# Kernel tuning notes

Measured on AMD Instinct MI355X. Metric: run time of the kernel, lower is better.

## Reference

```python
"""One layer of a bidirectional hybrid encoder trunk with parallel head groups (Hymba-style).

Inputs:
  x  (BATCH, SEQ, D_MODEL) float32 : residual stream
  p  (DEPTH, BATCH, SEQ, 256) float32 : per-layer input embeddings
  plus per-layer parameters stacked on a leading DEPTH axis, a shared T5 relative-bias table
  and the final RMSNorm gain.
Output:
  (BATCH, SEQ, D_MODEL) float32

Per layer:
  u = RMSNorm(h); one combined input projection u @ w_in whose columns are partitioned into
  head group A (global GQA, per-head RMS-normalised q/k, 2-D axial rotary over the token grid,
  swept in 128-query blocks) and head group B (windowed GQA, |i-j| <= 128, learned per-head
  sink logit, T5 bucketed relative bias, banded 128-blocks). Outputs of both groups are
  concatenated over heads and sent through one output projection; residual add.
  Then RMSNorm -> squared-ReLU MLP (4*D_MODEL) -> residual add.
  Then per-layer embedding: RMSNorm(p[i] @ W_ple) * sigmoid(RMSNorm(h) @ W_gate) added to h.
Final RMSNorm.
"""
import math
import jax, jax.numpy as jnp
from jax import lax

D_MODEL = 2048
BATCH = 2
SEQ = 4096
DEPTH = 1

HEAD_DIM = 128
D_MIX = D_MODEL
N_HEADS_A = 8
N_KV_A = 2
N_HEADS_B = 8
N_KV_B = 2
D_FF = 4 * D_MODEL
D_PLE = 256
GRID_W = 64
BLOCK_Q = 128
WINDOW = 128
N_BUCKETS = 32
MAX_DISTANCE = 128
ROPE_THETA = 10000.0
EPS = 1e-6
NEG_INF = -1e30

Q_A = N_HEADS_A * HEAD_DIM
KV_A = N_KV_A * HEAD_DIM
Q_B = N_HEADS_B * HEAD_DIM
KV_B = N_KV_B * HEAD_DIM
D_IN_PROJ = Q_A + 2 * KV_A + Q_B + 2 * KV_B


def rmsnorm(x, g):
    xf = x.astype(jnp.float32)
    y = xf * lax.rsqrt(jnp.mean(xf * xf, axis=-1, keepdims=True) + EPS)
    return (y * g.astype(jnp.float32)).astype(x.dtype)


def axial_rope_tables(seq):
    rows = seq // GRID_W
    row = jnp.repeat(jnp.arange(rows, dtype=jnp.int32), GRID_W)
    col = jnp.tile(jnp.arange(GRID_W, dtype=jnp.int32), rows)
    half = HEAD_DIM // 2
    inv_freq = ROPE_THETA ** (-jnp.arange(0, half, 2, dtype=jnp.float32) / half)
    ang_r = row.astype(jnp.float32)[:, None] * inv_freq
    ang_c = col.astype(jnp.float32)[:, None] * inv_freq
    return jnp.cos(ang_r), jnp.sin(ang_r), jnp.cos(ang_c), jnp.sin(ang_c)


def _rotate(x, cos, sin):
    x1, x2 = x[..., : x.shape[-1] // 2], x[..., x.shape[-1] // 2:]
    return jnp.concatenate([x1 * cos - x2 * sin, x2 * cos + x1 * sin], axis=-1)


def apply_axial_rope(x, tabs):
    cr, sr, cc, sc = tabs
    xf = x.astype(jnp.float32)
    half = HEAD_DIM // 2
    out = jnp.concatenate([_rotate(xf[..., :half], cr, sr), _rotate(xf[..., half:], cc, sc)], axis=-1)
    return out.astype(x.dtype)


def global_axial_attention(q, k, v, g_q, g_k, tabs):
    B, S, H, D = q.shape
    KV = k.shape[2]
    G = H // KV
    nb = S // BLOCK_Q
    q = apply_axial_rope(rmsnorm(q, g_q).transpose(0, 2, 1, 3), tabs)
    k = apply_axial_rope(rmsnorm(k, g_k).transpose(0, 2, 1, 3), tabs)
    v = v.transpose(0, 2, 1, 3)
    qb = q.reshape(B, KV, G, nb, BLOCK_Q, D).transpose(3, 0, 1, 2, 4, 5)
    scale = D ** -0.5

    def attend(q_blk):
        s = jnp.einsum('bkgqd,bksd->bkgqs', q_blk, k, preferred_element_type=jnp.float32) * scale
        pr = jax.nn.softmax(s, axis=-1)
        return jnp.einsum('bkgqs,bksd->bkgqd', pr.astype(v.dtype), v)

    o = lax.map(attend, qb)
    return o.transpose(1, 0, 4, 2, 3, 5).reshape(B, S, H * D)


def t5_bucket(rel):
    nb = N_BUCKETS // 2
    ret = jnp.where(rel > 0, nb, 0)
    n = jnp.abs(rel)
    max_exact = nb // 2
    nf = jnp.maximum(n, 1).astype(jnp.float32)
    large = max_exact + (jnp.log(nf / max_exact) / math.log(MAX_DISTANCE / max_exact)
                         * (nb - max_exact)).astype(jnp.int32)
    large = jnp.minimum(large, nb - 1)
    return ret + jnp.where(n < max_exact, n, large)


def window_sink_attention(q, k, v, rel_bias_table, sink):
    B, S, H, D = q.shape
    KV = k.shape[2]
    G = H // KV
    nb = S // BLOCK_Q
    Q = BLOCK_Q
    q = q.transpose(0, 2, 1, 3).reshape(B, KV, G, nb, Q, D)
    pad = ((0, 0), (0, 0), (Q, Q), (0, 0))
    kp = jnp.pad(k.transpose(0, 2, 1, 3), pad).reshape(B, KV, nb + 2, Q, D)
    vp = jnp.pad(v.transpose(0, 2, 1, 3), pad).reshape(B, KV, nb + 2, Q, D)
    kband = jnp.concatenate([kp[:, :, :-2], kp[:, :, 1:-1], kp[:, :, 2:]], axis=3)
    vband = jnp.concatenate([vp[:, :, :-2], vp[:, :, 1:-1], vp[:, :, 2:]], axis=3)
    s = jnp.einsum('bkgnqd,bknjd->bkgnqj', q, kband,
                   preferred_element_type=jnp.float32) * (D ** -0.5)
    r = jnp.arange(Q, dtype=jnp.int32)
    j = jnp.arange(3 * Q, dtype=jnp.int32)
    rel = (j[None, :] - Q) - r[:, None]
    bias = rel_bias_table[t5_bucket(rel)].astype(jnp.float32)
    bias = bias.transpose(2, 0, 1).reshape(KV, G, 1, Q, 3 * Q)
    kabs = jnp.arange(nb, dtype=jnp.int32)[:, None] * Q + j[None, :] - Q
    in_range = (kabs >= 0) & (kabs < S)
    mask = (jnp.abs(rel) <= WINDOW)[None, :, :] & in_range[:, None, :]
    s = jnp.where(mask, s + bias, NEG_INF)
    sink_col = jnp.broadcast_to(sink.astype(jnp.float32).reshape(1, KV, G, 1, 1, 1),
                                s.shape[:-1] + (1,))
    pr = jax.nn.softmax(jnp.concatenate([s, sink_col], axis=-1), axis=-1)[..., :-1]
    o = jnp.einsum('bkgnqj,bknjd->bkgnqd', pr.astype(vband.dtype), vband)
    return o.transpose(0, 3, 4, 1, 2, 5).reshape(B, S, H * D)


def setup_inputs(seed: int = 0) -> dict:
    key = jax.random.key(seed)
    ks = jax.random.split(key, 20)
    f32 = jnp.float32

    def nrm(k, shape, scale):
        return jax.random.normal(k, shape, f32) * scale

    def gain(k, shape):
        return 1.0 + 0.02 * jax.random.normal(k, shape, f32)

    return {
        "x": nrm(ks[0], (BATCH, SEQ, D_MODEL), 1.0),
        "p": nrm(ks[1], (DEPTH, BATCH, SEQ, D_PLE), 1.0),
        "attn_norm_g": gain(ks[2], (DEPTH, D_MODEL)),
        "w_in": nrm(ks[3], (DEPTH, D_MODEL, D_IN_PROJ), D_MODEL ** -0.5),
        "q_norm_g": gain(ks[4], (DEPTH, HEAD_DIM)),
        "k_norm_g": gain(ks[5], (DEPTH, HEAD_DIM)),
        "sink_logits": nrm(ks[6], (DEPTH, N_HEADS_B), 1.0),
        "w_out": nrm(ks[7], (DEPTH, D_MIX, D_MODEL), D_MIX ** -0.5),
        "mlp_norm_g": gain(ks[8], (DEPTH, D_MODEL)),
        "w_up": nrm(ks[9], (DEPTH, D_MODEL, D_FF), D_MODEL ** -0.5),
        "w_down": nrm(ks[10], (DEPTH, D_FF, D_MODEL), D_FF ** -0.5),
        "ple_w": nrm(ks[11], (DEPTH, D_PLE, D_MODEL), D_PLE ** -0.5),
        "ple_norm_g": gain(ks[12], (DEPTH, D_MODEL)),
        "gate_norm_g": gain(ks[13], (DEPTH, D_MODEL)),
        "w_gate": nrm(ks[14], (DEPTH, D_MODEL, D_MODEL), D_MODEL ** -0.5),
        "rel_bias_table": nrm(ks[15], (N_BUCKETS, N_HEADS_B), 0.5),
        "final_norm_g": gain(ks[16], (D_MODEL,)),
    }


def reference(x, p, attn_norm_g, w_in, q_norm_g, k_norm_g, sink_logits, w_out,
              mlp_norm_g, w_up, w_down, ple_w, ple_norm_g, gate_norm_g, w_gate,
              rel_bias_table, final_norm_g):
    B, S, _ = x.shape
    tabs = axial_rope_tables(S)
    splits = [Q_A, Q_A + KV_A, Q_A + 2 * KV_A, Q_A + 2 * KV_A + Q_B, Q_A + 2 * KV_A + Q_B + KV_B]
    h = x
    for i in range(DEPTH):
        u = rmsnorm(h, attn_norm_g[i])
        proj = u @ w_in[i]
        qa, ka, va, qb, kb, vb = jnp.split(proj, splits, axis=-1)
        oa = global_axial_attention(
            qa.reshape(B, S, N_HEADS_A, HEAD_DIM), ka.reshape(B, S, N_KV_A, HEAD_DIM),
            va.reshape(B, S, N_KV_A, HEAD_DIM), q_norm_g[i], k_norm_g[i], tabs)
        ob = window_sink_attention(
            qb.reshape(B, S, N_HEADS_B, HEAD_DIM), kb.reshape(B, S, N_KV_B, HEAD_DIM),
            vb.reshape(B, S, N_KV_B, HEAD_DIM), rel_bias_table, sink_logits[i])
        h = h + jnp.concatenate([oa, ob], axis=-1) @ w_out[i]
        m = rmsnorm(h, mlp_norm_g[i])
        h = h + jnp.square(jax.nn.relu(m @ w_up[i])) @ w_down[i]
        e = rmsnorm(p[i] @ ple_w[i], ple_norm_g[i])
        gate = jax.nn.sigmoid(rmsnorm(h, gate_norm_g[i]) @ w_gate[i])
        h = h + gate * e
    return rmsnorm(h, final_norm_g)
```

## Files before the change

### kernel.hip

```cpp
#include <hip/hip_runtime.h>
#include <hip/hip_cooperative_groups.h>
#include <hip/hip_bf16.h>
#include <cstdio>
#include <cstdint>
#include <cmath>
namespace cg = cooperative_groups;
namespace pg8 {
#define PG8_LAS __attribute__((address_space(3)))
typedef unsigned short bf16_t;
typedef short bf16x8 __attribute__((ext_vector_type(8)));
typedef float f32x4 __attribute__((ext_vector_type(4)));
typedef float f32x2 __attribute__((ext_vector_type(2)));
typedef unsigned u32x4 __attribute__((ext_vector_type(4)));
typedef unsigned u32x2 __attribute__((ext_vector_type(2)));
constexpr int BM = 256, BK = 64, HALF = 128, HTB = HALF * BK * 2, STAGE_BYTES = 8 * HTB, NXCD = 8, WGM = 8;

__host__ __device__ __forceinline__ int lds_byte(int r, int c) { const int st = (r >> 4) * 2 + (c >> 5), rr = r & 15, cc = c & 31, ob = rr * 64 + cc * 2; return st * 1024 + (ob ^ (((ob >> 9) & 1) << 5)); }
__host__ __device__ __forceinline__ void stage_rc(int b, int& R, int& C) { const int st = b / 1024, sb = b % 1024, swz = sb ^ (((sb >> 9) & 1) << 5); R = (st >> 1) * 16 + swz / 64; C = (st & 1) * 32 + (swz % 64) / 2; }
__host__ __device__ __forceinline__ int perm32(int rho) { const int n = rho >> 4, i = rho & 15; return 8 * (i >> 2) + 4 * n + (i & 3); }

struct Unit { int pm, pn; };
struct Gemm { const bf16_t* A; const bf16_t* Bt; int M, N, K; };

struct StaticOrder {
    int nM, nN, nwg, G, c;
    __host__ __device__ void init(int M, int N, int G_, int c_) { nM = M / BM; nN = N / BM; nwg = nM * nN; G = G_; c = c_; }
    __host__ __device__ bool next(int i, Unit& u) const {
        const long L = (long)i * G + c; if (L >= nwg) return false;
        int wgid = (int)L; { const int q = nwg / NXCD, r = nwg % NXCD, xcd = wgid % NXCD, off = wgid / NXCD; wgid = (xcd < r ? xcd * (q + 1) : r * (q + 1) + (xcd - r) * q) + off; }
        const int nig = WGM * nN, gid = wgid / nig, fm = gid * WGM, gsz = (nM - fm) < WGM ? (nM - fm) : WGM;
        u.pm = fm + ((wgid % nig) % gsz); u.pn = (wgid % nig) / gsz; return true;
    }
    __device__ __forceinline__ void a_ready(const Unit&) const {}
    __device__ __forceinline__ void done(const Unit&) const {}
};

__device__ __forceinline__ int lane_id() { int l; asm volatile("v_mbcnt_lo_u32_b32 %0, -1, 0\n\tv_mbcnt_hi_u32_b32 %0, -1, %0" : "=v"(l)); return l; }
__device__ __forceinline__ unsigned cvt_pk_bf16(float lo, float hi) { unsigned r; asm volatile("v_cvt_pk_bf16_f32 %0, %1, %2" : "=v"(r) : "v"(lo), "v"(hi)); return r; }
__device__ __forceinline__ float bf_lo(unsigned w) { return __uint_as_float(w << 16); }
__device__ __forceinline__ float bf_hi(unsigned w) { return __uint_as_float(w & 0xffff0000u); }


struct EpiBf16 {
    static constexpr bool PERM = true, AFTER_DRAIN = false;
    bf16_t* O; int ldc;
    __device__ __forceinline__ void operator()(const f32x4 (&acc)[2][2][4][2], const Unit& u, int wr, int wc, int fr, int fq) const {
        const int row0 = u.pm * BM + wr * 64 + fr; const int col0 = u.pn * BM + wc * 32 + 8 * fq;
#pragma unroll
        for (int ai = 0; ai < 2; ++ai)
#pragma unroll
            for (int m = 0; m < 4; ++m) { bf16_t* rowp = O + (size_t)(row0 + ai * HALF + m * 16) * ldc + col0;
#pragma unroll
                for (int bj = 0; bj < 2; ++bj) { const f32x4 v0 = acc[ai][bj][m][0], v1 = acc[ai][bj][m][1];
                    u32x4 w; w.x = cvt_pk_bf16(v0[0], v0[1]); w.y = cvt_pk_bf16(v0[2], v0[3]); w.z = cvt_pk_bf16(v1[0], v1[1]); w.w = cvt_pk_bf16(v1[2], v1[3]);
                    *(u32x4*)(rowp + bj * HALF) = w; } }
    }
};

__device__ __forceinline__ float row_rs(const float* ss, int row, float inv_n, float eps) {
    const f32x4 a = *(const f32x4*)(ss + (size_t)row * 8), b = *(const f32x4*)(ss + (size_t)row * 8 + 4);
    const float s = ((a[0] + a[1]) + (a[2] + a[3])) + ((b[0] + b[1]) + (b[2] + b[3]));
    return 1.0f / sqrtf(s * inv_n + eps);
}

struct EpiUp {
    static constexpr bool PERM = true, AFTER_DRAIN = false;
    bf16_t* O; int ldc; const float* ss; float inv_n, eps;
    __device__ __forceinline__ void operator()(const f32x4 (&acc)[2][2][4][2], const Unit& u, int wr, int wc, int fr, int fq) const {
        const int row0 = u.pm * BM + wr * 64 + fr; const int col0 = u.pn * BM + wc * 32 + 8 * fq;
#pragma unroll
        for (int ai = 0; ai < 2; ++ai)
#pragma unroll
            for (int m = 0; m < 4; ++m) { const int row = row0 + ai * HALF + m * 16; const float rs = row_rs(ss, row, inv_n, eps);
                bf16_t* rowp = O + (size_t)row * ldc + col0;
#pragma unroll
                for (int bj = 0; bj < 2; ++bj) { f32x4 v0 = acc[ai][bj][m][0] * rs, v1 = acc[ai][bj][m][1] * rs;
#pragma unroll
                    for (int i = 0; i < 4; ++i) { float a = v0[i] > 0.f ? v0[i] : 0.f, b = v1[i] > 0.f ? v1[i] : 0.f; v0[i] = a * a; v1[i] = b * b; }
                    u32x4 w; w.x = cvt_pk_bf16(v0[0], v0[1]); w.y = cvt_pk_bf16(v0[2], v0[3]); w.z = cvt_pk_bf16(v1[0], v1[1]); w.w = cvt_pk_bf16(v1[2], v1[3]);
                    *(u32x4*)(rowp + bj * HALF) = w; } }
    }
};

template <bool RES, bool F32OUT> struct EpiRes {
    static constexpr bool PERM = false, AFTER_DRAIN = true;
    const float* base; float* out; bf16_t* ob; int ldc; float* ss;
    __device__ __forceinline__ void fused(f32x4 (&acc)[2][2][4][2], const Unit& u, int wr, int wc, int fr, int fq, PG8_LAS unsigned char* lds, int wid, int lane) const {
        PG8_LAS float* P = (PG8_LAS float*)lds;
        const int col0 = u.pn * BM + wc * 32 + 4 * fq;
#pragma unroll
        for (int ai = 0; ai < 2; ++ai)
#pragma unroll
            for (int m = 0; m < 4; ++m) { const int r = ai * HALF + wr * 64 + m * 16 + fr; const size_t off = (size_t)(u.pm * BM + r) * ldc + col0; float s = 0.f;
#pragma unroll
                for (int bj = 0; bj < 2; ++bj)
#pragma unroll
                    for (int n = 0; n < 2; ++n) { f32x4 v = acc[ai][bj][m][n]; const size_t o2 = off + bj * HALF + n * 16;
                        if (RES) v += *(const f32x4*)(base + o2);
                        if (F32OUT) *(f32x4*)(out + o2) = v;
                        u32x2 w; w.x = cvt_pk_bf16(v[0], v[1]); w.y = cvt_pk_bf16(v[2], v[3]); *(u32x2*)(ob + o2) = w;
                        s += (v[0] * v[0] + v[1] * v[1]) + (v[2] * v[2] + v[3] * v[3]); }
                s += __shfl_xor(s, 16); s += __shfl_xor(s, 32);
                if (fq == 0) P[r * 4 + wc] = s;
                if (m & 1) asm volatile("" ::: "memory"); }
        asm volatile("s_waitcnt lgkmcnt(0)" ::: "memory"); __builtin_amdgcn_s_barrier(); asm volatile("" ::: "memory");
        const int t = wid * 64 + lane;
        if (t < 256) { const f32x4 p = ((const PG8_LAS f32x4*)P)[t]; ss[(size_t)(u.pm * BM + t) * 8 + u.pn] = (p[0] + p[1]) + (p[2] + p[3]); }
        asm volatile("s_waitcnt lgkmcnt(0)" ::: "memory"); __builtin_amdgcn_s_barrier(); asm volatile("" ::: "memory");
    }
};

struct EpiGate {
    static constexpr bool PERM = false, AFTER_DRAIN = true;
    float* out; const bf16_t* eraw; const float* ss2; const float* sse; const float* gple; float* ss3; int ldc; float inv_n, eps;
    __device__ __forceinline__ void fused(f32x4 (&acc)[2][2][4][2], const Unit& u, int wr, int wc, int fr, int fq, PG8_LAS unsigned char* lds, int wid, int lane) const {
        PG8_LAS float* P = (PG8_LAS float*)lds;
        const int col0 = u.pn * BM + wc * 32 + 4 * fq;
        f32x4 gp[2][2];
#pragma unroll
        for (int bj = 0; bj < 2; ++bj)
#pragma unroll
            for (int n = 0; n < 2; ++n) gp[bj][n] = *(const f32x4*)(gple + col0 + bj * HALF + n * 16);
#pragma unroll
        for (int ai = 0; ai < 2; ++ai)
#pragma unroll
            for (int m = 0; m < 4; ++m) { const int r = ai * HALF + wr * 64 + m * 16 + fr; const int row = u.pm * BM + r; const size_t off = (size_t)row * ldc + col0; float s = 0.f;
                const float rs2 = row_rs(ss2, row, inv_n, eps), rse = row_rs(sse, row, inv_n, eps);
#pragma unroll
                for (int bj = 0; bj < 2; ++bj)
#pragma unroll
                    for (int n = 0; n < 2; ++n) { const size_t o2 = off + bj * HALF + n * 16; const f32x4 a = acc[ai][bj][m][n] * rs2;
                        const u32x2 ew = *(const u32x2*)(eraw + o2); const f32x4 h2 = *(const f32x4*)(out + o2);
                        f32x4 e; e[0] = bf_lo(ew.x); e[1] = bf_hi(ew.x); e[2] = bf_lo(ew.y); e[3] = bf_hi(ew.y);
                        e = e * rse * gp[bj][n];
                        f32x4 v;
#pragma unroll
                        for (int i = 0; i < 4; ++i) { const float g = 1.0f / (1.0f + __expf(-a[i])); v[i] = h2[i] + g * e[i]; }
                        *(f32x4*)(out + o2) = v;
                        s += (v[0] * v[0] + v[1] * v[1]) + (v[2] * v[2] + v[3] * v[3]); }
                s += __shfl_xor(s, 16); s += __shfl_xor(s, 32);
                if (fq == 0) P[r * 4 + wc] = s;
                if (m & 1) asm volatile("" ::: "memory"); }
        asm volatile("s_waitcnt lgkmcnt(0)" ::: "memory"); __builtin_amdgcn_s_barrier(); asm volatile("" ::: "memory");
        const int t = wid * 64 + lane;
        if (t < 256) { const f32x4 p = ((const PG8_LAS f32x4*)P)[t]; ss3[(size_t)(u.pm * BM + t) * 8 + u.pn] = (p[0] + p[1]) + (p[2] + p[3]); }
        asm volatile("s_waitcnt lgkmcnt(0)" ::: "memory"); __builtin_amdgcn_s_barrier(); asm volatile("" ::: "memory");
    }
};

template <class Epi, class Sched, bool ALIGN_EPI = false, bool SP2 = false>
__device__ __forceinline__ void gemm_phase(PG8_LAS unsigned char* lds, const Gemm g, const Sched& S, const Epi& E, int wave_s) {
    const int wid = wave_s, lane = lane_id(), tid = wid * 64 + lane, wr = wid >> 2, wc = wid & 3, fr = lane & 15, fq = lane >> 4;
    const int K = g.K, nt = K / BK;
    unsigned voffA[2], voffB[2];
#pragma unroll
    for (int i = 0; i < 2; ++i) { int R, C; stage_rc(tid * 16 + i * 8192, R, C); const int Rb = Epi::PERM ? ((R & ~31) + perm32(R & 31)) : R;
        voffA[i] = (unsigned)(R * K + C) * 2u; voffB[i] = (unsigned)(Rb * K + C) * 2u; }
    const size_t kstep = (size_t)(BK * 2);
    const size_t hstep = (size_t)HALF * K * 2;
// ... 149 lines not shown
#pragma unroll
  for (int r = 0; r < 16; ++r) p1[r] = __builtin_amdgcn_exp2f(p1[r]);
  float ps = 0;
#pragma unroll
  for (int r = 0; r < 16; ++r) ps += p0[r];
#pragma unroll
  for (int r = 0; r < 16; ++r) ps += p1[r];
  { auto rr = __builtin_amdgcn_permlane32_swap(__float_as_uint(ps), __float_as_uint(ps), false, false);
    ps = __uint_as_float(rr[0]) + __uint_as_float(rr[1]); }
  l_reg = l_reg * alpha + ps;
#define PK4(P, BASE, OUT) do { unsigned a0 = cvtpk(P[BASE + 0], P[BASE + 1]), a1 = cvtpk(P[BASE + 2], P[BASE + 3]);   \
    unsigned b0 = cvtpk(P[BASE + 4], P[BASE + 5]), b1 = cvtpk(P[BASE + 6], P[BASE + 7]);                              \
    auto r0 = __builtin_amdgcn_permlane32_swap(a0, b0, false, false); auto r1 = __builtin_amdgcn_permlane32_swap(a1, b1, false, false); \
    u32x4 w = {r0[0], r1[0], r0[1], r1[1]}; OUT = *reinterpret_cast<bf16x8*>(&w); } while (0)
  PK4(p0, 0, pa0); PK4(p0, 8, pa1); PK4(p1, 0, pa2); PK4(p1, 8, pa3);
#undef PK4
}
__device__ __forceinline__ void qkt(f32x16& p0, f32x16& p1, const bf16* Ks, const bf16x8* qr, int r32, int hi) {
  p0 = f32x16{}; p1 = f32x16{};
#pragma unroll
  for (int d0 = 0; d0 < 8; ++d0) { int cb = (d0 * 16 + hi * 8) * 2;
    bf16x8 b0 = *reinterpret_cast<const bf16x8*>((const char*)Ks + KSWZ(r32, cb));
    bf16x8 b1 = *reinterpret_cast<const bf16x8*>((const char*)Ks + KSWZ(32 + r32, cb));
    p0 = __builtin_amdgcn_mfma_f32_32x32x16_bf16(b0, qr[d0], p0, 0, 0, 0);
    p1 = __builtin_amdgcn_mfma_f32_32x32x16_bf16(b1, qr[d0], p1, 0, 0, 0); }
}
__device__ __forceinline__ int v_st(int k, int c) { const int kk = (k & ~0xC) | ((k & 4) << 1) | ((k & 8) >> 1); return ((kk >> 3) * 4 + (c >> 5)) * 512 + ((kk & 7) * 32 + (c & 31)) * 2; }
__device__ __forceinline__ int v_rd_base(int lane) { return ((lane & 3) << 3) | (((lane >> 2) & 3) << 6) | (((lane >> 4) & 1) << 5) | (((lane >> 5) & 1) << 8); }
constexpr int v_rd_off(int d0, int ks, int half) { return d0 * 512 + ks * 4096 + half * 2048; }
template <int OFF> __device__ __forceinline__ s16x4 tr_read(int vb) {
  s16x4 r; asm volatile("ds_read_b64_tr_b16 %0, %1 offset:%2" : "=&v"(r) : "v"(vb), "i"(OFF) : "memory"); return r;
}
template <int D0> __device__ __forceinline__ void pv_one(f32x16& od, int vb, bf16x8 pa0, bf16x8 pa1, bf16x8 pa2, bf16x8 pa3) {
  const s16x4 l0 = tr_read<v_rd_off(D0, 0, 0)>(vb), h0 = tr_read<v_rd_off(D0, 0, 1)>(vb), l1 = tr_read<v_rd_off(D0, 1, 0)>(vb), h1 = tr_read<v_rd_off(D0, 1, 1)>(vb);
  const s16x4 l2 = tr_read<v_rd_off(D0, 2, 0)>(vb), h2 = tr_read<v_rd_off(D0, 2, 1)>(vb), l3 = tr_read<v_rd_off(D0, 3, 0)>(vb), h3 = tr_read<v_rd_off(D0, 3, 1)>(vb);
  asm volatile("s_waitcnt lgkmcnt(0)" ::: "memory"); SBAR();
#define PK(L, H) (bf16x8){L[0], L[1], L[2], L[3], H[0], H[1], H[2], H[3]}
  od = __builtin_amdgcn_mfma_f32_32x32x16_bf16(pa0, PK(l0, h0), od, 0, 0, 0);
  od = __builtin_amdgcn_mfma_f32_32x32x16_bf16(pa1, PK(l1, h1), od, 0, 0, 0);
  od = __builtin_amdgcn_mfma_f32_32x32x16_bf16(pa2, PK(l2, h2), od, 0, 0, 0);
  od = __builtin_amdgcn_mfma_f32_32x32x16_bf16(pa3, PK(l3, h3), od, 0, 0, 0);
#undef PK
}
__device__ __forceinline__ void pv_d0(f32x16* o, int vb, bf16x8 pa0, bf16x8 pa1, bf16x8 pa2, bf16x8 pa3) {
  pv_one<0>(o[0], vb, pa0, pa1, pa2, pa3); pv_one<1>(o[1], vb, pa0, pa1, pa2, pa3); pv_one<2>(o[2], vb, pa0, pa1, pa2, pa3); pv_one<3>(o[3], vb, pa0, pa1, pa2, pa3);
}
__device__ __forceinline__ void wmask(f32x16& p0, f32x16& p1, const float* tbl, int kt0, int qpos, int hi) {
#pragma unroll
  for (int r = 0; r < 16; ++r) {
    const int rel0 = kt0 + crow(r, hi) - qpos, rel1 = rel0 + 32;
    const bool ok0 = (unsigned)(rel0 + 128) <= 256u, ok1 = (unsigned)(rel1 + 128) <= 256u;
    const float b0 = tbl[ok0 ? rel0 + 128 : 0], b1 = tbl[ok1 ? rel1 + 128 : 0];
    p0[r] = ok0 ? p0[r] + b0 : -INFINITY; p1[r] = ok1 ? p1[r] + b1 : -INFINITY;
  }
}

template <bool WIN, int SD>
__device__ __forceinline__ void attn_unit(const bf16* __restrict__ Qb, const bf16* __restrict__ Kh, const bf16* __restrict__ Vh,
                                          bf16* __restrict__ Ob, int k_lo, int NT, int q0, const float* __restrict__ gtbl, float sinkv, char* lds, int wave_s) {
  const int wid = wave_s, lane = pg8::lane_id(), tid = wid * 64 + lane, r32 = lane & 31, hi = lane >> 5;
  bf16* V_lds = (bf16*)lds; bf16* K_lds = (bf16*)(lds + 2 * SHM_V);
  float* ws = (float*)(lds + SHM_WS) + wid * 64; float* li_l = ws; float* al_l = ws + 32;
  float* tbl = (float*)(lds + SHM_TBL);
  __syncthreads();
  if (WIN) { if (tid < 257) tbl[tid] = gtbl[tid]; }
  float m_reg = WIN ? sinkv * (1.0f / SCALE) : -1e30f, l_reg = WIN ? 1.f : 0.f; f32x16 o[4] = {}; bf16x8 qr[8];
  const bf16* Qw = Qb + (long)(wid * QBLK + r32) * LDQ + hi * 8;
#pragma unroll
  for (int d0 = 0; d0 < 8; ++d0) qr[d0] = *reinterpret_cast<const bf16x8*>(Qw + d0 * 16);
  const int sr = tid >> 4, sc = (tid & 15) * 8, vst0 = v_st(sr, sc), vst1 = v_st(32 + sr, sc);
  const int vb0 = (int)(uintptr_t)V_lds + v_rd_base(lane);
  const int qpos = q0 + wid * QBLK + r32;
  struct { bf16x8 vs0, vs1, ks0, ks1; } sr_[SD];
#define SLOAD(i, k0) do { sr_[i].vs0 = *reinterpret_cast<const bf16x8*>(&Vh[(long)((k0) + sr) * LDK + sc]); sr_[i].vs1 = *reinterpret_cast<const bf16x8*>(&Vh[(long)((k0) + 32 + sr) * LDK + sc]); \
    sr_[i].ks0 = *reinterpret_cast<const bf16x8*>(&Kh[(long)((k0) + sr) * LDK + sc]); sr_[i].ks1 = *reinterpret_cast<const bf16x8*>(&Kh[(long)((k0) + 32 + sr) * LDK + sc]); } while (0)
#define SWRITE(b, i) do { *(bf16x8*)((char*)V_lds + (b) * SHM_V + vst0) = sr_[i].vs0;          \
    *(bf16x8*)((char*)V_lds + (b) * SHM_V + vst1) = sr_[i].vs1; int kc = sc * 2;               \
    *(bf16x8*)((char*)K_lds + (b) * SHM_K + KSWZ(sr, kc)) = sr_[i].ks0;                       \
    *(bf16x8*)((char*)K_lds + (b) * SHM_K + KSWZ(32 + sr, kc)) = sr_[i].ks1; } while (0)
#define SWAIT() do { if constexpr (SD == 2) asm volatile("s_waitcnt vmcnt(4)" ::: "memory"); else asm volatile("s_waitcnt vmcnt(0)" ::: "memory"); } while (0)
#define RESC(a) do { if (__any((a) < 1.f)) { if (hi == 0) al_l[r32] = (a); asm volatile("s_waitcnt lgkmcnt(0)" ::: "memory"); \
    _Pragma("unroll") for (int d = 0; d < 4; ++d) _Pragma("unroll") for (int r = 0; r < 16; ++r) o[d][r] *= al_l[crow(r, hi)]; } } while (0)
#define WM(P0, P1, t) do { if (WIN) wmask(P0, P1, tbl, k_lo + (t) * KVBLK, qpos, hi); } while (0)
  f32x16 pA0, pA1, pB0, pB1; float mnA, mnB, alA, alB; bf16x8 pa0, pa1, pa2, pa3;
  constexpr int SE = 0, SO = SD - 1;
  SLOAD(SE, k_lo); asm volatile("s_waitcnt vmcnt(0)" ::: "memory"); SWRITE(0, SE); __syncthreads();
  qkt(pA0, pA1, K_lds, qr, r32, hi); WM(pA0, pA1, 0); partialSM(pA0, pA1, m_reg, mnA, alA);
  SLOAD(SO, k_lo + KVBLK); if constexpr (SD == 2) { if (2 < NT) SLOAD(SE, k_lo + 2 * KVBLK); }
  SWAIT(); SWRITE(1, SO); __syncthreads();
  for (int j = 1; j + 1 < NT; j += 2) {
    SBAR(); qkt(pB0, pB1, (bf16*)((char*)K_lds + SHM_K), qr, r32, hi);
    finishSM(pA0, pA1, alA, l_reg, pa0, pa1, pa2, pa3); SBAR();
    SLOAD(SO, k_lo + (j + SD) * KVBLK); SBAR();
    pv_d0(o, vb0, pa0, pa1, pa2, pa3); WM(pB0, pB1, j); partialSM(pB0, pB1, m_reg, mnB, alB);
    __syncthreads(); SWAIT(); SWRITE(0, SE);
    RESC(alB); __syncthreads();
    SBAR(); qkt(pA0, pA1, K_lds, qr, r32, hi);
    finishSM(pB0, pB1, alB, l_reg, pa0, pa1, pa2, pa3); SBAR();
    if (SD == 1 || j + 3 < NT) SLOAD(SE, k_lo + (j + 1 + SD) * KVBLK); SBAR();
    pv_d0(o, vb0 + (int)SHM_V, pa0, pa1, pa2, pa3); WM(pA0, pA1, j + 1); partialSM(pA0, pA1, m_reg, mnA, alA);
    __syncthreads(); SWAIT(); SWRITE(1, SO);
    RESC(alA); __syncthreads();
  }
  SBAR(); qkt(pB0, pB1, (bf16*)((char*)K_lds + SHM_K), qr, r32, hi);
  finishSM(pA0, pA1, alA, l_reg, pa0, pa1, pa2, pa3); SBAR();
  pv_d0(o, vb0, pa0, pa1, pa2, pa3); WM(pB0, pB1, NT - 1); partialSM(pB0, pB1, m_reg, mnB, alB);
  __syncthreads(); RESC(alB);
  finishSM(pB0, pB1, alB, l_reg, pa0, pa1, pa2, pa3); SBAR();
  pv_d0(o, vb0 + (int)SHM_V, pa0, pa1, pa2, pa3);
  if (hi == 0) li_l[r32] = l_reg; asm volatile("s_waitcnt lgkmcnt(0)" ::: "memory");
  float rli[16];
#pragma unroll
  for (int r = 0; r < 16; ++r) rli[r] = __builtin_amdgcn_rcpf(li_l[crow(r, hi)]);
  bf16* Ow = Ob + (long)(wid * QBLK) * LDO;
#pragma unroll
  for (int r = 0; r < 16; ++r) { int orow = crow(r, hi);
#pragma unroll
    for (int d0 = 0; d0 < 4; ++d0) Ow[(long)orow * LDO + d0 * 32 + r32] = __float2bfloat16(o[d0][r] * rli[r]); }
#undef SLOAD
#undef SWRITE
#undef SWAIT
#undef RESC
#undef WM
}
#undef KSWZ
#undef SBAR
}
namespace mk {
#define LAS __attribute__((address_space(3)))
typedef unsigned short bf16;
typedef unsigned v4u __attribute__((ext_vector_type(4)));
typedef unsigned v2u __attribute__((ext_vector_type(2)));
typedef float f32x4 __attribute__((ext_vector_type(4)));
constexpr int NWAVES = 8;
constexpr int M = 8192, DM = 2048, SEQ = 4096, NPROJ = 3072, DFF = 8192, DPLE = 256;
constexpr float EPS = 1e-6f;
constexpr size_t MiB = 1u << 20;
constexpr size_t WS_CTL = 0;
constexpr size_t WS_BIASREL = 64 * 1024;
constexpr size_t WS_ROPE = 96 * 1024;
constexpr size_t WS_SS1 = 2 * MiB, WS_SS2 = WS_SS1 + 256 * 1024, WS_SSE = WS_SS2 + 256 * 1024, WS_SS3 = WS_SSE + 256 * 1024;
constexpr size_t WS_WDOWN = 4 * MiB, WS_WGATE = 36 * MiB, WS_PLEW = 44 * MiB, WS_PB = 45 * MiB, WS_ACT = 49 * MiB, WS_WUP = 81 * MiB, WS_ERAW = WS_WUP;
constexpr size_t WS_BIG = 113 * MiB, WS_WIN = WS_BIG, WS_WOUT = 125 * MiB, WS_QKV = 133 * MiB, WS_O = 181 * MiB, WS_H = WS_BIG, WS_END = 241 * MiB;
constexpr int LDS_BYTES = 147456;
constexpr int RING_BYTES = 131072;

__device__ __forceinline__ unsigned f2bf(float f) { unsigned u = __builtin_bit_cast(unsigned, f); return (u + 0x7fffu + ((u >> 16) & 1u)) >> 16; }
__device__ __forceinline__ unsigned pk2(float lo, float hi) { return f2bf(lo) | (f2bf(hi) << 16); }
__device__ __forceinline__ float wave_sum(float v) {
#pragma unroll
    for (int o = 1; o < 64; o <<= 1) v += __shfl_xor(v, o);
    return v;
}
__device__ __forceinline__ void transpose_item(const float* __restrict__ W, int K, int N, bf16* __restrict__ WT, const float* __restrict__ kscale, LAS float* scr, int item, int lane) {
    const int nblk = N / 32, kb = item / nblk, nb = item % nblk, k0 = 64 * kb, n0 = 32 * nb;
#pragma unroll 8
    for (int i = 0; i < 32; ++i) { const int kk = 2 * i + (lane >> 5); float v = W[(size_t)(k0 + kk) * N + n0 + (lane & 31)]; if (kscale) v *= kscale[k0 + kk]; scr[kk * 33 + (lane & 31)] = v; }
    asm volatile("s_waitcnt lgkmcnt(0)" ::: "memory");
    const int c = lane & 7;
#pragma unroll
    for (int j = 0; j < 4; ++j) { const int n = (lane >> 3) + 8 * j; const LAS float* s = scr + (8 * c) * 33 + n;
        v4u o; o.x = pk2(s[0 * 33], s[1 * 33]); o.y = pk2(s[2 * 33], s[3 * 33]); o.z = pk2(s[4 * 33], s[5 * 33]); o.w = pk2(s[6 * 33], s[7 * 33]);
        *(v4u*)(WT + (size_t)(n0 + n) * K + k0 + 8 * c) = o; }
    asm volatile("s_waitcnt lgkmcnt(0)" ::: "memory");
}


#define XB_TMO      128
#define XB_XCNT(j)  (256  + 64 * (j))
#define XB_XSUB(j)  (1280 + 64 * (j))
#define XB_XGEN(j)  (2304 + 64 * (j))
#define XB_TOP      3328
#define XB_TOPGEN   3392
#define XCD_BAR_WORDS 3456
#define XB_SPIN_CAP (1u << 22)
__device__ __forceinline__ unsigned xb_ld(unsigned* p)              { return __hip_atomic_load(p, __ATOMIC_RELAXED, __HIP_MEMORY_SCOPE_AGENT); }
__device__ __forceinline__ unsigned xb_add(unsigned* p, unsigned v) { return __hip_atomic_fetch_add(p, v, __ATOMIC_RELAXED, __HIP_MEMORY_SCOPE_AGENT); }
__device__ __forceinline__ unsigned xb_xcc_id() { return (unsigned)__builtin_amdgcn_s_getreg((3 << 11) | 20) & 0xFu; }
#define XB_SPIN(cond, bar) do { unsigned _sp = 0; while (cond) { __builtin_amdgcn_s_sleep(1); \
    if ((++_sp & 255u) == 0u) { if (xb_ld(&(bar)[XB_TMO])) break; if (_sp > XB_SPIN_CAP) { atomicAdd(&(bar)[XB_TMO], 1u); break; } } } } while (0)
struct XcdBarrier { unsigned* bar; unsigned x; volatile LAS unsigned* st; };
__device__ __forceinline__ XcdBarrier xcd_barrier_post(unsigned* bar, volatile LAS unsigned* st, bool t0) {
    XcdBarrier b; b.bar = bar; b.x = xb_xcc_id(); b.st = st;
    if (t0) (void)xb_add(&bar[XB_XCNT(b.x)], 1u);
    return b;
}
__device__ __forceinline__ void xcd_barrier_complete(unsigned* bar, unsigned x, unsigned& nloc, unsigned& nx) {
    const unsigned G = gridDim.x * gridDim.y * gridDim.z;
    unsigned sum, cnt, mine, sp = 0u;
    for (;;) {
        sum = 0u; cnt = 0u; mine = 0u;
#pragma unroll
        for (unsigned j = 0; j < 16; ++j) { const unsigned c = xb_ld(&bar[XB_XCNT(j)]); sum += c; cnt += (c > 0u) ? 1u : 0u; mine = (j == x) ? c : mine; }
        if (sum == G) break;
        __builtin_amdgcn_s_sleep(1);
        if ((++sp & 255u) == 0u) { if (xb_ld(&bar[XB_TMO])) break; if (sp > XB_SPIN_CAP) { atomicAdd(&bar[XB_TMO], 1u); break; } }
    }
    nloc = mine > 0u ? mine : 1u; nx = cnt > 0u ? cnt : 1u;
}
__device__ __forceinline__ void xcd_barrier(const XcdBarrier& b, bool t0) {
    asm volatile("s_waitcnt vmcnt(0)" ::: "memory");
    __syncthreads();
    if (t0) {
        unsigned* bar = b.bar;
        __builtin_amdgcn_s_waitcnt(0);
        unsigned nloc = b.st[0], nx = b.st[1];
        if (nloc == 0u) { xcd_barrier_complete(bar, b.x, nloc, nx); b.st[0] = nloc; b.st[1] = nx; }
        const unsigned old = xb_add(&bar[XB_XSUB(b.x)], 1u);
        const unsigned gen = old / nloc;
        if (old + 1u == (gen + 1u) * nloc) {
            __builtin_amdgcn_fence(__ATOMIC_RELEASE, "agent");
            asm volatile("s_waitcnt vmcnt(0)" ::: "memory");
            const unsigned og = xb_add(&bar[XB_TOP], 1u);
            const unsigned tg = og / nx;
            if (og + 1u == (tg + 1u) * nx) xb_add(&bar[XB_TOPGEN], 1u);
            else XB_SPIN(xb_ld(&bar[XB_TOPGEN]) == tg, bar);
            __builtin_amdgcn_fence(__ATOMIC_ACQUIRE, "agent");
            xb_add(&bar[XB_XGEN(b.x)], 1u);
            asm volatile("s_waitcnt vmcnt(0)" ::: "memory");
        } else {
            XB_SPIN(xb_ld(&bar[XB_XGEN(b.x)]) == gen, bar);
            __builtin_amdgcn_fence(__ATOMIC_ACQUIRE, "agent");
            asm volatile("s_waitcnt vmcnt(0)" ::: "memory");
        }
    }
    __syncthreads();
}
constexpr int CW_BAR = 4096;
constexpr size_t CTL_ZERO_BYTES = 64 * 1024;
constexpr int MISC_OFF = RING_BYTES + 320;

struct Args { const float* in[17]; float* out; unsigned char* ws; int ph_lo, ph_hi; };
constexpr int N_PHASES = 9;

__global__ void __launch_bounds__(NWAVES * 64, 2) mk_fwd(Args args) {
    extern __shared__ __attribute__((aligned(16))) unsigned char lds[];
    cg::grid_group grid = cg::this_grid();
    LAS unsigned char* ldsl = (LAS unsigned char*)lds;
    const int wave = __builtin_amdgcn_readfirstlane((int)threadIdx.x >> 6);
#define LANE_TID const int lane = pg8::lane_id(); const int tid = wave * 64 + lane; (void)tid; (void)lane
    const int G = gridDim.x, bx = blockIdx.x;
    const int vcu = (G % 8 == 0) ? (bx % 8) * (G / 8) + bx / 8 : bx;
    const int gw = vcu * NWAVES + wave, NGW = G * NWAVES;
    unsigned char* ws = args.ws;
    const float* x = args.in[0]; const float* p = args.in[1]; const float* g_attn = args.in[2]; const float* w_in = args.in[3];
    const float* gq = args.in[4]; const float* gk = args.in[5]; const float* sink = args.in[6]; const float* w_out = args.in[7];
    const float* g_mlp = args.in[8]; const float* w_up = args.in[9]; const float* w_down = args.in[10]; const float* ple_w = args.in[11];
    const float* g_ple = args.in[12]; const float* g_gate = args.in[13]; const float* w_gate = args.in[14]; const float* table = args.in[15];
    const float* g_final = args.in[16];
    float* out = args.out;
    bf16* WinT = (bf16*)(ws + WS_WIN); bf16* WoutT = (bf16*)(ws + WS_WOUT); bf16* WupT = (bf16*)(ws + WS_WUP); bf16* WdownT = (bf16*)(ws + WS_WDOWN);
    bf16* PleT = (bf16*)(ws + WS_PLEW); bf16* WgateT = (bf16*)(ws + WS_WGATE); bf16* PB = (bf16*)(ws + WS_PB); bf16* ACT = (bf16*)(ws + WS_ACT);
    bf16* QKV = (bf16*)(ws + WS_QKV); bf16* OB = (bf16*)(ws + WS_O); bf16* HB = (bf16*)(ws + WS_H); bf16* ERAW = (bf16*)(ws + WS_ERAW);
    float* SS1 = (float*)(ws + WS_SS1); float* SS2 = (float*)(ws + WS_SS2); float* SSE = (float*)(ws + WS_SSE); float* SS3 = (float*)(ws + WS_SS3);
    float* BIASREL = (float*)(ws + WS_BIASREL); float* ROPE = (float*)(ws + WS_ROPE);
    const int lo = args.ph_lo, hi = args.ph_hi;
    const bool t0 = (wave == 0) && (pg8::lane_id() == 0);
    volatile LAS unsigned* MISC = (volatile LAS unsigned*)(ldsl + MISC_OFF);
    if (t0) { MISC[8] = 0u; MISC[9] = 0u; }
    __syncthreads();
    XcdBarrier xbar; xbar.bar = (unsigned*)(ws + WS_CTL) + CW_BAR; xbar.x = 0; xbar.st = MISC + 8;
    if (hi - lo > 1) xbar = xcd_barrier_post((unsigned*)(ws + WS_CTL) + CW_BAR, MISC + 8, t0);
#ifndef MK_PHMASK
#define MK_PHMASK 0x1ff
#endif
#define IN(k) ((((MK_PHMASK) >> (k)) & 1) && lo <= (k) && (k) < hi)
#ifndef MK_CG_SEAMS
#define MK_CG_SEAMS 0x0
#endif
#define SEAM(k) do { if (IN(k) && IN((k) + 1)) { if ((MK_CG_SEAMS >> (k)) & 1) grid.sync(); else xcd_barrier(xbar, (wave == 0) && (pg8::lane_id() == 0)); } } while (0)

    if (IN(0)) {
        LANE_TID;
        LAS float* scr = (LAS float*)(ldsl + wave * 16384);
        constexpr int I_IN = (DM / 64) * (NPROJ / 32), I_OUT = (DM / 64) * (DM / 32), I_UP = (DM / 64) * (DFF / 32), I_DOWN = (DFF / 64) * (DM / 32), I_PLE = (DPLE / 64) * (DM / 32), I_GATE = I_OUT;
        constexpr int NITEMS = I_IN + I_OUT + I_UP + I_DOWN + I_PLE + I_GATE;
        for (int it = gw; it < NITEMS; it += NGW) {
            int r = it;
            if (r < I_IN) { transpose_item(w_in, DM, NPROJ, WinT, nullptr, scr, r, lane); continue; } r -= I_IN;
            if (r < I_OUT) { transpose_item(w_out, DM, DM, WoutT, nullptr, scr, r, lane); continue; } r -= I_OUT;
            if (r < I_UP) { transpose_item(w_up, DM, DFF, WupT, g_mlp, scr, r, lane); continue; } r -= I_UP;
            if (r < I_DOWN) { transpose_item(w_down, DFF, DM, WdownT, nullptr, scr, r, lane); continue; } r -= I_DOWN;
            if (r < I_PLE) { transpose_item(ple_w, DPLE, DM, PleT, nullptr, scr, r, lane); continue; } r -= I_PLE;
            transpose_item(w_gate, DM, DM, WgateT, g_gate, scr, r, lane);
        }
        for (int m = gw; m < M; m += NGW) {
            const f32x4* xr = (const f32x4*)(x + (size_t)m * DM) + lane; const f32x4* gr = (const f32x4*)g_attn + lane;
            f32x4 v[8]; float s = 0.f;
#pragma unroll
            for (int j = 0; j < 8; ++j) { v[j] = xr[64 * j]; s += (v[j][0] * v[j][0] + v[j][1] * v[j][1]) + (v[j][2] * v[j][2] + v[j][3] * v[j][3]); }
            const float rs = 1.0f / sqrtf(wave_sum(s) * (1.f / DM) + EPS);
            unsigned long long* o8 = (unsigned long long*)(ACT + (size_t)m * DM) + lane;
#pragma unroll
            for (int j = 0; j < 8; ++j) { const f32x4 gg = gr[64 * j]; const f32x4 y = v[j] * rs * gg;
                o8[64 * j] = (unsigned long long)pk2(y[0], y[1]) | ((unsigned long long)pk2(y[2], y[3]) << 32); }
        }
        for (int m = gw; m < M; m += NGW) {
            const f32x4 v = ((const f32x4*)(p + (size_t)m * DPLE))[lane];
            ((unsigned long long*)(PB + (size_t)m * DPLE))[lane] = (unsigned long long)pk2(v[0], v[1]) | ((unsigned long long)pk2(v[2], v[3]) << 32);
        }
        for (int i = bx * 512 + tid; i < 8 * 260; i += G * 512) { const int h = i / 260, j = i % 260; float v = 0.f;
            if (j <= 256) { const int rel = j - 128; const int ret = rel > 0 ? 16 : 0; const int n = rel < 0 ? -rel : rel; int large;
                if (n < 12) large = 8; else if (n < 16) large = 9; else if (n < 23) large = 10; else if (n < 32) large = 11; else if (n < 46) large = 12; else if (n < 64) large = 13; else if (n < 91) large = 14; else large = 15;
                const int bucket = ret + (n < 8 ? n : large); v = table[bucket * 8 + h] * (1.0f / att::SCALE); }
            BIASREL[i] = v; }
        for (int i = bx * 512 + tid; i < 64 * 32; i += G * 512) { const int pos = i >> 5, f = i & 31; const float inv = powf(10000.0f, -(float)(2 * f) / 64.0f); const float ang = (float)pos * inv;
            ROPE[i] = cosf(ang); ROPE[2048 + i] = sinf(ang); }
    }
    SEAM(0);
    if (IN(1)) {
        pg8::Gemm g{ACT, WinT, M, NPROJ, DM}; pg8::StaticOrder S; S.init(M, NPROJ, G, bx);
        pg8::EpiBf16 E{QKV, NPROJ};
        pg8::gemm_phase<pg8::EpiBf16, pg8::StaticOrder, true, true>(ldsl, g, S, E, wave);
    }
    SEAM(1);
    if (IN(2)) {
        LANE_TID;
        for (int it = gw; it < M * 10; it += NGW) {
            const int row = it / 10, head = it % 10; const int t = row % SEQ;
            bf16* pr = QKV + (size_t)row * NPROJ + head * 128; const float* gg = head < 8 ? gq : gk;
            const int half = lane >> 5, i = lane & 31; const int d1 = 64 * half + i, d2 = d1 + 32;
            float x1 = __uint_as_float((unsigned)pr[d1] << 16), x2 = __uint_as_float((unsigned)pr[d2] << 16);
            const float rs = 1.0f / sqrtf(wave_sum(x1 * x1 + x2 * x2) * (1.f / 128.f) + EPS);
            x1 = x1 * rs * gg[d1]; x2 = x2 * rs * gg[d2];
            const int pos = half ? (t & 63) : (t >> 6);
            const float c = ROPE[pos * 32 + i], sn = ROPE[2048 + pos * 32 + i];
            pr[d1] = (bf16)f2bf(x1 * c - x2 * sn); pr[d2] = (bf16)f2bf(x2 * c + x1 * sn);
        }
    }
    SEAM(2);
    if (IN(3)) {
#ifndef MK_NO_DENSE
        for (int u = vcu; u < 256; u += G) {
            const int b = u >> 7, h = (u >> 4) & 7, qb = u & 15; const int q0 = qb * 256;
            const size_t rowb = (size_t)b * SEQ;
            const att::bf16* Qb = (const att::bf16*)QKV + (rowb + q0) * NPROJ + h * 128;
            const att::bf16* Kh = (const att::bf16*)QKV + rowb * NPROJ + 1024 + (h >> 2) * 128;
            const att::bf16* Vh = (const att::bf16*)QKV + rowb * NPROJ + 1280 + (h >> 2) * 128;
            att::bf16* Ob = (att::bf16*)OB + (rowb + q0) * DM + h * 128;
            att::attn_unit<false, 2>(Qb, Kh, Vh, Ob, 0, SEQ / 64, q0, nullptr, 0.f, (char*)lds, wave);
        }
#endif
#ifndef MK_NO_WIN
        for (int u = vcu; u < 256; u += G) {
            const int b = u >> 7, h = (u >> 4) & 7, qb = u & 15; const int q0 = qb * 256;
            const size_t rowb = (size_t)b * SEQ;
            const att::bf16* Qb = (const att::bf16*)QKV + (rowb + q0) * NPROJ + 1536 + h * 128;
            const att::bf16* Kh = (const att::bf16*)QKV + rowb * NPROJ + 2560 + (h >> 2) * 128;
            const att::bf16* Vh = (const att::bf16*)QKV + rowb * NPROJ + 2816 + (h >> 2) * 128;
            att::bf16* Ob = (att::bf16*)OB + (rowb + q0) * DM + 1024 + h * 128;
            int klo = q0 - 128; if (klo < 0) klo = 0; int khi = q0 + 384; if (khi > SEQ) khi = SEQ;
            att::attn_unit<true, 1>(Qb, Kh, Vh, Ob, klo, (khi - klo) / 64, q0, BIASREL + h * 260, sink[h], (char*)lds, wave);
        }
#endif
        __syncthreads();
    }
    SEAM(3);
    if (IN(4)) {
        pg8::Gemm g{OB, WoutT, M, DM, DM}; pg8::StaticOrder S; S.init(M, DM, G, bx);
        pg8::EpiRes<true, true> E{x, out, ACT, DM, SS1};
        pg8::gemm_phase<pg8::EpiRes<true, true>, pg8::StaticOrder, false, true>(ldsl, g, S, E, wave);
    }
    SEAM(4);
    if (IN(5)) {
        pg8::Gemm g{ACT, WupT, M, DFF, DM}; pg8::StaticOrder S; S.init(M, DFF, G, bx);
        pg8::EpiUp E{HB, DFF, SS1, 1.f / DM, EPS};
        pg8::gemm_phase<pg8::EpiUp, pg8::StaticOrder, true, true>(ldsl, g, S, E, wave);
    }
    SEAM(5);
    if (IN(6)) {
        { pg8::Gemm g{HB, WdownT, M, DM, DFF}; pg8::StaticOrder S; S.init(M, DM, G, bx);
          pg8::EpiRes<true, true> E{out, out, ACT, DM, SS2};
          pg8::gemm_phase<pg8::EpiRes<true, true>, pg8::StaticOrder, false, true>(ldsl, g, S, E, wave); }
        { pg8::Gemm g{PB, PleT, M, DM, DPLE}; pg8::StaticOrder S; S.init(M, DM, G, bx);
          pg8::EpiRes<false, false> E{nullptr, nullptr, ERAW, DM, SSE};
          pg8::gemm_phase<pg8::EpiRes<false, false>, pg8::StaticOrder, false, true>(ldsl, g, S, E, wave); }
    }
    SEAM(6);
    if (IN(7)) {
        pg8::Gemm g{ACT, WgateT, M, DM, DM}; pg8::StaticOrder S; S.init(M, DM, G, bx);
        pg8::EpiGate E{out, ERAW, SS2, SSE, g_ple, SS3, DM, 1.f / DM, EPS};
        pg8::gemm_phase<pg8::EpiGate, pg8::StaticOrder, false, true>(ldsl, g, S, E, wave);
    }
    SEAM(7);
    if (IN(8)) {
        LANE_TID;
        for (int m = gw; m < M; m += NGW) {
            const float rs = pg8::row_rs(SS3, m, 1.f / DM, EPS);
            f32x4* orow = (f32x4*)(out + (size_t)m * DM) + lane; const f32x4* gr = (const f32x4*)g_final + lane;
#pragma unroll
            for (int j = 0; j < 8; ++j) { const f32x4 v = orow[64 * j]; orow[64 * j] = v * rs * gr[64 * j]; }
        }
    }
#undef IN
#undef SEAM
}

static void launch(void* const* d_in, float* out, unsigned char* ws, hipStream_t stream, int n_launch_mode  ) {
    static int grid = 0;
    if (grid == 0) {
        int dev = 0, cus = 0, per_cu = 0;
        hipGetDevice(&dev); hipDeviceGetAttribute(&cus, hipDeviceAttributeMultiprocessorCount, dev);
        hipFuncSetAttribute((const void*)mk_fwd, hipFuncAttributeMaxDynamicSharedMemorySize, LDS_BYTES);
        hipOccupancyMaxActiveBlocksPerMultiprocessor(&per_cu, (const void*)mk_fwd, NWAVES * 64, LDS_BYTES);
        if (per_cu < 1) { fprintf(stderr, "mk: occupancy query says %d blocks/CU\n", per_cu); per_cu = 1; }
        grid = cus * 1;
        (void)hipGetLastError();
    }
    (void)hipMemsetAsync(ws + WS_CTL, 0, CTL_ZERO_BYTES, stream);
    Args a{};
    for (int i = 0; i < 17; ++i) a.in[i] = (const float*)d_in[i];
    a.out = out; a.ws = ws;
    if (n_launch_mode == 0) {
        a.ph_lo = 0; a.ph_hi = N_PHASES; void* ar[] = {&a};
        hipError_t e = hipLaunchCooperativeKernel((const void*)mk_fwd, dim3(grid), dim3(NWAVES * 64), ar, LDS_BYTES, stream);
        if (e != hipSuccess) fprintf(stderr, "mk: cooperative launch failed: %s\n", hipGetErrorString(e));
    } else {
        for (int ph = 0; ph < N_PHASES; ++ph) { a.ph_lo = ph; a.ph_hi = ph + 1; void* ar[] = {&a};
            hipError_t e = hipLaunchCooperativeKernel((const void*)mk_fwd, dim3(grid), dim3(NWAVES * 64), ar, LDS_BYTES, stream);
            if (e != hipSuccess) { fprintf(stderr, "mk: launch %d failed: %s\n", ph, hipGetErrorString(e)); break; } }
    }
}
}

extern "C" void kernel_launch(void* const* d_in, const int* in_sizes, int n_in, void* d_out, int out_size, void* d_ws, size_t ws_size, hipStream_t stream) {
  if (ws_size < mk::WS_END) { fprintf(stderr, "kernel_launch: workspace too small: %zu < %zu\n", ws_size, (size_t)mk::WS_END); return; }
  mk::launch(d_in, (float*)d_out, (unsigned char*)d_ws, stream, 0);
}
```

Measured before the change: 1.113 ms.

## Pipeline weight transposes with 64x64 tiles and defer w_down transpose into GEMM slack

Weight transpose-to-bf16 now works on 64x64 tiles using vectorized f32x4 loads and a swizzled LDS layout. Each tile is software-pipelined so the next tile's global loads are issued before the current tile is emitted. The w_down transpose leaves phase 0 and runs on blocks left idle by the tail of the input-projection GEMM, hiding it behind that GEMM's imbalance. The input RMSNorm loop also handles two rows per wave to raise memory-level parallelism. Costs are higher register pressure (16-32 f32x4 per lane) and an extra block sync in phase 1. A debug REP macro for duplicating phases is added but is off by default.

Measured after the change: 1.047 ms. -5.9%, faster.

```diff
diff --git a/kernel.hip b/kernel.hip
--- a/kernel.hip
+++ b/kernel.hip
@@ -5,6 +5,7 @@
 #include <cstdint>
 #include <cmath>
 namespace cg = cooperative_groups;
+
 namespace pg8 {
 #define PG8_LAS __attribute__((address_space(3)))
 typedef unsigned short bf16_t;
@@ -460,19 +461,27 @@
     for (int o = 1; o < 64; o <<= 1) v += __shfl_xor(v, o);
     return v;
 }
-__device__ __forceinline__ void transpose_item(const float* __restrict__ W, int K, int N, bf16* __restrict__ WT, const float* __restrict__ kscale, LAS float* scr, int item, int lane) {
-    const int nblk = N / 32, kb = item / nblk, nb = item % nblk, k0 = 64 * kb, n0 = 32 * nb;
-#pragma unroll 8
-    for (int i = 0; i < 32; ++i) { const int kk = 2 * i + (lane >> 5); float v = W[(size_t)(k0 + kk) * N + n0 + (lane & 31)]; if (kscale) v *= kscale[k0 + kk]; scr[kk * 33 + (lane & 31)] = v; }
+struct TrDesc { const float* W; bf16* WT; const float* ks; int K, N, item; };
+__device__ __forceinline__ void tr_load(const TrDesc& d, f32x4 (&v)[16], int lane) {
+    const int nkb = d.K / 64, kb = d.item % nkb, nb = d.item / nkb, k0 = 64 * kb, n0 = 64 * nb; const int g = lane & 15, kr = lane >> 4;
+#pragma unroll
+    for (int i = 0; i < 16; ++i) v[i] = *(const f32x4*)(d.W + (size_t)(k0 + kr + 4 * i) * d.N + n0 + 4 * g);
+}
+__device__ __forceinline__ void tr_write(const TrDesc& d, const f32x4 (&v)[16], LAS float* scr, int lane) {
+    const int nkb = d.K / 64, kb = d.item % nkb, k0 = 64 * kb; const int g = lane & 15, kr = lane >> 4;
+#pragma unroll
+    for (int i = 0; i < 16; ++i) { const int kk = kr + 4 * i; f32x4 t = v[i]; if (d.ks) t = t * d.ks[k0 + kk];
+        *(LAS f32x4*)(scr + kk * 64 + 4 * (g ^ ((kk >> 3) & 7))) = t; }
     asm volatile("s_waitcnt lgkmcnt(0)" ::: "memory");
-    const int c = lane & 7;
-#pragma unroll
-    for (int j = 0; j < 4; ++j) { const int n = (lane >> 3) + 8 * j; const LAS float* s = scr + (8 * c) * 33 + n;
-        v4u o; o.x = pk2(s[0 * 33], s[1 * 33]); o.y = pk2(s[2 * 33], s[3 * 33]); o.z = pk2(s[4 * 33], s[5 * 33]); o.w = pk2(s[6 * 33], s[7 * 33]);
-        *(v4u*)(WT + (size_t)(n0 + n) * K + k0 + 8 * c) = o; }
+}
+__device__ __forceinline__ void tr_emit(const TrDesc& d, LAS float* scr, int lane) {
+    const int nkb = d.K / 64, kb = d.item % nkb, nb = d.item / nkb, k0 = 64 * kb, n0 = 64 * nb; const int c = lane & 7;
+#pragma unroll
+    for (int j = 0; j < 8; ++j) { const int n = (lane >> 3) + 8 * j; const LAS float* sp = scr + (8 * c) * 64 + 4 * ((n >> 2) ^ c) + (n & 3);
+        v4u o; o.x = pk2(sp[0 * 64], sp[1 * 64]); o.y = pk2(sp[2 * 64], sp[3 * 64]); o.z = pk2(sp[4 * 64], sp[5 * 64]); o.w = pk2(sp[6 * 64], sp[7 * 64]);
+        *(v4u*)(d.WT + (size_t)(n0 + n) * d.K + k0 + 8 * c) = o; }
     asm volatile("s_waitcnt lgkmcnt(0)" ::: "memory");
 }
-
 
 #define XB_TMO      128
 #define XB_XCNT(j)  (256  + 64 * (j))
@@ -576,32 +585,46 @@
 #ifndef MK_CG_SEAMS
 #define MK_CG_SEAMS 0x0
 #endif
+#ifndef MK_DUP
+#define MK_DUP -1
+#endif
+#define REP(k) for (int rep_ = 0; rep_ < ((MK_DUP) == (k) ? 2 : 1); ++rep_)
 #define SEAM(k) do { if (IN(k) && IN((k) + 1)) { if ((MK_CG_SEAMS >> (k)) & 1) grid.sync(); else xcd_barrier(xbar, (wave == 0) && (pg8::lane_id() == 0)); } } while (0)
 
-    if (IN(0)) {
+    if (IN(0)) REP(0) {
         LANE_TID;
         LAS float* scr = (LAS float*)(ldsl + wave * 16384);
-        constexpr int I_IN = (DM / 64) * (NPROJ / 32), I_OUT = (DM / 64) * (DM / 32), I_UP = (DM / 64) * (DFF / 32), I_DOWN = (DFF / 64) * (DM / 32), I_PLE = (DPLE / 64) * (DM / 32), I_GATE = I_OUT;
-        constexpr int NITEMS = I_IN + I_OUT + I_UP + I_DOWN + I_PLE + I_GATE;
-        for (int it = gw; it < NITEMS; it += NGW) {
-            int r = it;
-            if (r < I_IN) { transpose_item(w_in, DM, NPROJ, WinT, nullptr, scr, r, lane); continue; } r -= I_IN;
-            if (r < I_OUT) { transpose_item(w_out, DM, DM, WoutT, nullptr, scr, r, lane); continue; } r -= I_OUT;
-            if (r < I_UP) { transpose_item(w_up, DM, DFF, WupT, g_mlp, scr, r, lane); continue; } r -= I_UP;
-            if (r < I_DOWN) { transpose_item(w_down, DFF, DM, WdownT, nullptr, scr, r, lane); continue; } r -= I_DOWN;
-            if (r < I_PLE) { transpose_item(ple_w, DPLE, DM, PleT, nullptr, scr, r, lane); continue; } r -= I_PLE;
-            transpose_item(w_gate, DM, DM, WgateT, g_gate, scr, r, lane);
-        }
-        for (int m = gw; m < M; m += NGW) {
-            const f32x4* xr = (const f32x4*)(x + (size_t)m * DM) + lane; const f32x4* gr = (const f32x4*)g_attn + lane;
-            f32x4 v[8]; float s = 0.f;
-#pragma unroll
-            for (int j = 0; j < 8; ++j) { v[j] = xr[64 * j]; s += (v[j][0] * v[j][0] + v[j][1] * v[j][1]) + (v[j][2] * v[j][2] + v[j][3] * v[j][3]); }
-            const float rs = 1.0f / sqrtf(wave_sum(s) * (1.f / DM) + EPS);
-            unsigned long long* o8 = (unsigned long long*)(ACT + (size_t)m * DM) + lane;
-#pragma unroll
-            for (int j = 0; j < 8; ++j) { const f32x4 gg = gr[64 * j]; const f32x4 y = v[j] * rs * gg;
-                o8[64 * j] = (unsigned long long)pk2(y[0], y[1]) | ((unsigned long long)pk2(y[2], y[3]) << 32); }
+        constexpr int I_IN = (DM / 64) * (NPROJ / 64), I_OUT = (DM / 64) * (DM / 64), I_UP = (DM / 64) * (DFF / 64), I_PLE = (DPLE / 64) * (DM / 64), I_GATE = I_OUT;
+        constexpr int NITEMS = I_IN + I_OUT + I_UP + I_PLE + I_GATE;
+#define P0_DESC(d, it_) do { int r_ = (it_); \
+            if (r_ < I_IN) { d = TrDesc{w_in, WinT, nullptr, DM, NPROJ, r_}; } else { r_ -= I_IN; \
+            if (r_ < I_UP) { d = TrDesc{w_up, WupT, g_mlp, DM, DFF, r_}; } else { r_ -= I_UP; \
+            if (r_ < I_OUT) { d = TrDesc{w_out, WoutT, nullptr, DM, DM, r_}; } else { r_ -= I_OUT; \
+            if (r_ < I_PLE) { d = TrDesc{ple_w, PleT, nullptr, DPLE, DM, r_}; } else { r_ -= I_PLE; d = TrDesc{w_gate, WgateT, g_gate, DM, DM, r_}; } } } } } while (0)
+        if (gw < NITEMS) {
+            f32x4 tv[16]; TrDesc cur, nxt; int it = gw; P0_DESC(cur, it); tr_load(cur, tv, lane);
+            for (;;) { const int itn = it + NGW; const bool more = itn < NITEMS;
+                tr_write(cur, tv, scr, lane);
+                if (more) { P0_DESC(nxt, itn); tr_load(nxt, tv, lane); }
+                tr_emit(cur, scr, lane);
+                if (!more) break; cur = nxt; it = itn; }
+        }
+#undef P0_DESC
+        for (int m = gw; m < M; m += 2 * NGW) {
+            const int m2 = m + NGW;
+            const bool has2 = m2 < M;
+            const f32x4* xr = (const f32x4*)(x + (size_t)m * DM) + lane; const f32x4* xr2 = (const f32x4*)(x + (size_t)(has2 ? m2 : m) * DM) + lane; const f32x4* gr = (const f32x4*)g_attn + lane;
+            f32x4 v[8], w[8]; float s = 0.f, s2 = 0.f;
+#pragma unroll
+            for (int j = 0; j < 8; ++j) { v[j] = xr[64 * j]; w[j] = xr2[64 * j]; }
+#pragma unroll
+            for (int j = 0; j < 8; ++j) { s += (v[j][0] * v[j][0] + v[j][1] * v[j][1]) + (v[j][2] * v[j][2] + v[j][3] * v[j][3]); s2 += (w[j][0] * w[j][0] + w[j][1] * w[j][1]) + (w[j][2] * w[j][2] + w[j][3] * w[j][3]); }
+            const float rs = 1.0f / sqrtf(wave_sum(s) * (1.f / DM) + EPS), rs2 = 1.0f / sqrtf(wave_sum(s2) * (1.f / DM) + EPS);
+            unsigned long long* o8 = (unsigned long long*)(ACT + (size_t)m * DM) + lane; unsigned long long* o82 = (unsigned long long*)(ACT + (size_t)m2 * DM) + lane;
+#pragma unroll
+            for (int j = 0; j < 8; ++j) { const f32x4 gg = gr[64 * j]; const f32x4 y = v[j] * rs * gg, y2 = w[j] * rs2 * gg;
+                o8[64 * j] = (unsigned long long)pk2(y[0], y[1]) | ((unsigned long long)pk2(y[2], y[3]) << 32);
+                if (has2) o82[64 * j] = (unsigned long long)pk2(y2[0], y2[1]) | ((unsigned long long)pk2(y2[2], y2[3]) << 32); }
         }
         for (int m = gw; m < M; m += NGW) {
             const f32x4 v = ((const f32x4*)(p + (size_t)m * DPLE))[lane];
@@ -616,10 +639,31 @@
             ROPE[i] = cosf(ang); ROPE[2048 + i] = sinf(ang); }
     }
     SEAM(0);
-    if (IN(1)) {
+    if (IN(1)) REP(1) {
         pg8::Gemm g{ACT, WinT, M, NPROJ, DM}; pg8::StaticOrder S; S.init(M, NPROJ, G, bx);
         pg8::EpiBf16 E{QKV, NPROJ};
         pg8::gemm_phase<pg8::EpiBf16, pg8::StaticOrder, true, true>(ldsl, g, S, E, wave);
+        { const int nfull = ((M / 256) * (NPROJ / 256)) % G;
+          if (nfull == 0 || bx >= nfull) { LANE_TID;
+            const int nslack = nfull == 0 ? G : G - nfull, sidx = nfull == 0 ? bx : bx - nfull;
+            LAS float* scr = (LAS float*)(ldsl + wave * 16384);
+            constexpr int I_DOWN = (DFF / 64) * (DM / 64);
+            int it = sidx * NWAVES + wave; const int st = nslack * NWAVES;
+            f32x4 tA[16], tB[16];
+            TrDesc dA{w_down, WdownT, nullptr, DFF, DM, it}, dB{w_down, WdownT, nullptr, DFF, DM, it + st};
+            if (dA.item < I_DOWN) tr_load(dA, tA, lane);
+            if (dB.item < I_DOWN) tr_load(dB, tB, lane);
+            while (dA.item < I_DOWN) {
+                tr_write(dA, tA, scr, lane);
+                TrDesc nA{w_down, WdownT, nullptr, DFF, DM, dA.item + 2 * st}; if (nA.item < I_DOWN) tr_load(nA, tA, lane);
+                tr_emit(dA, scr, lane); dA = nA;
+                if (dB.item >= I_DOWN) break;
+                tr_write(dB, tB, scr, lane);
+                TrDesc nB{w_down, WdownT, nullptr, DFF, DM, dB.item + 2 * st}; if (nB.item < I_DOWN) tr_load(nB, tB, lane);
+                tr_emit(dB, scr, lane); dB = nB;
+            }
+        } }
+        __syncthreads();
     }
     SEAM(1);
     if (IN(2)) {
@@ -637,7 +681,7 @@
         }
     }
     SEAM(2);
-    if (IN(3)) {
+    if (IN(3)) REP(3) {
 #ifndef MK_NO_DENSE
         for (int u = vcu; u < 256; u += G) {
             const int b = u >> 7, h = (u >> 4) & 7, qb = u & 15; const int q0 = qb * 256;
@@ -664,13 +708,13 @@
         __syncthreads();
     }
     SEAM(3);
-    if (IN(4)) {
+    if (IN(4)) REP(4) {
         pg8::Gemm g{OB, WoutT, M, DM, DM}; pg8::StaticOrder S; S.init(M, DM, G, bx);
         pg8::EpiRes<true, true> E{x, out, ACT, DM, SS1};
         pg8::gemm_phase<pg8::EpiRes<true, true>, pg8::StaticOrder, false, true>(ldsl, g, S, E, wave);
     }
     SEAM(4);
-    if (IN(5)) {
+    if (IN(5)) REP(5) {
         pg8::Gemm g{ACT, WupT, M, DFF, DM}; pg8::StaticOrder S; S.init(M, DFF, G, bx);
         pg8::EpiUp E{HB, DFF, SS1, 1.f / DM, EPS};
         pg8::gemm_phase<pg8::EpiUp, pg8::StaticOrder, true, true>(ldsl, g, S, E, wave);
```
